# Kernel optimization log

Measured on AMD Instinct MI355X. Metric: run time of the kernel, lower is better.

## Reference

```python
"""Hybrid diffusion / flow-matching backbone: DEPTH interleaved layers over latent tokens with a context prefix.

Layer i uses token mixer (i mod 2): 0 = multi-scale centred pooling mixer (PoolFormer style),
1 = multi-head latent attention (DeepSeek-V3 style, low-rank q and kv, decoupled 2-D axial rotary key).
Each mixer branch carries a SiLU gate path (Mamba-block style) instead of a separate channel mixer.
Sandwich RMSNorm around every sub-layer, adaLN shift/scale/gate from SiLU(c) (latent) or SiLU(c_ctx) (context).
Context tokens share all layer weights, read only context tokens; latent tokens read context + latent.

Inputs:  x (BATCH, SEQ, D_MODEL), c (BATCH, D_MODEL), ctx (BATCH, CTX_LEN, D_MODEL), c_ctx (D_MODEL,), weights.
Output:  latent stream (BATCH, SEQ, D_MODEL).
"""
import jax, jax.numpy as jnp
from jax import lax

D_MODEL = 2048
BATCH = 8
SEQ = 2048
DEPTH = 2

GRID_W = 64
CTX_LEN = 256
N_MIXERS = 2
N_POOL_LAYERS = (DEPTH + N_MIXERS - 1) // N_MIXERS
N_MLA_LAYERS = DEPTH // N_MIXERS
POOL_WIDTH = D_MODEL
POOL_GROUPS = 4
POOL_GROUP_DIM = POOL_WIDTH // POOL_GROUPS
POOL_WINDOWS = (2, 4, 8, 16)
MLA_HEADS = 16
Q_LORA_RANK = 512
KV_LORA_RANK = 512
QK_NOPE_DIM = 128
QK_ROPE_DIM = 64
V_HEAD_DIM = 128
MLA_WIDTH = MLA_HEADS * V_HEAD_DIM
MLA_IN_WIDTH = Q_LORA_RANK + KV_LORA_RANK + QK_ROPE_DIM + MLA_WIDTH
MLA_SCALE = (QK_NOPE_DIM + QK_ROPE_DIM) ** -0.5
ROPE_BASE = 10000.0
Q_BLOCK = 128
NORM_EPS = 1e-6


def rms_norm(x, g):
    xf = x.astype(jnp.float32)
    y = xf * lax.rsqrt(jnp.mean(xf * xf, axis=-1, keepdims=True) + NORM_EPS)
    return (y * g.astype(jnp.float32)).astype(x.dtype)


def centred_multiscale_pool(u):
    """u (B, L, G, Cg): group g averages over a centred window POOL_WINDOWS[g] (valid positions only),
    via prefix sums, minus the token itself."""
    L = u.shape[1]
    uf = u.astype(jnp.float32)
    cs = jnp.concatenate([jnp.zeros_like(uf[:, :1]), jnp.cumsum(uf, axis=1)], axis=1)
    win = jnp.array(POOL_WINDOWS, dtype=jnp.int32)
    left = win // 2
    right = win - 1 - left
    t = jnp.arange(L, dtype=jnp.int32)[:, None]
    hi = jnp.minimum(t + right + 1, L)
    lo = jnp.maximum(t - left, 0)
    g = jnp.arange(POOL_GROUPS, dtype=jnp.int32)[None, :]
    s = cs[:, hi, g] - cs[:, lo, g]
    mean = s / (hi - lo).astype(jnp.float32)[None, :, :, None]
    return (mean - uf).astype(u.dtype)


def pool_branch(h, w_in, w_grp, b_grp, scale, w_out):
    """h (B, L, D) -> (B, L, D). One sequence (context or latent) pooled on its own."""
    B, L, _ = h.shape
    u, gate = jnp.split(h @ w_in, 2, axis=-1)
    p = centred_multiscale_pool(u.reshape(B, L, POOL_GROUPS, POOL_GROUP_DIM))
    p = jnp.einsum('blgc,gcd->blgd', p, w_grp) + b_grp
    y = p.reshape(B, L, POOL_WIDTH) * scale
    return (y * jax.nn.silu(gate)) @ w_out


def axial_rope_tables(L):
    """2-D axial rotary tables for a flattened grid of ROWS x GRID_W tokens: (L, 2, QK_ROPE_DIM//4)."""
    rows = L // GRID_W
    row = jnp.repeat(jnp.arange(rows, dtype=jnp.float32), GRID_W)
    col = jnp.tile(jnp.arange(GRID_W, dtype=jnp.float32), rows)
    n = QK_ROPE_DIM // 4
    freqs = ROPE_BASE ** (-jnp.arange(n, dtype=jnp.float32) / n)
    ang = jnp.stack([row[:, None] * freqs, col[:, None] * freqs], axis=1)
    return jnp.cos(ang), jnp.sin(ang)


def apply_axial_rope(x, cos, sin):
    """x (..., QK_ROPE_DIM): first half rotated by row angle, second half by column angle."""
    xs = x.reshape(x.shape[:-1] + (2, 2, QK_ROPE_DIM // 4))
    x1, x2 = xs[..., 0, :], xs[..., 1, :]
    cos = cos.astype(x.dtype)
    sin = sin.astype(x.dtype)
    out = jnp.stack([x1 * cos - x2 * sin, x1 * sin + x2 * cos], axis=-2)
    return out.reshape(x.shape)


def mla_project(h, w_in, q_norm, kv_norm, w_uq, w_ukv, rope):
    B, L, _ = h.shape
    proj = h @ w_in
    c_q, c_kv, k_r, gate = jnp.split(
        proj, [Q_LORA_RANK, Q_LORA_RANK + KV_LORA_RANK, Q_LORA_RANK + KV_LORA_RANK + QK_ROPE_DIM], axis=-1)
    q = (rms_norm(c_q, q_norm) @ w_uq).reshape(B, L, MLA_HEADS, QK_NOPE_DIM + QK_ROPE_DIM)
    q_nope, q_rope = q[..., :QK_NOPE_DIM], q[..., QK_NOPE_DIM:]
    kv = (rms_norm(c_kv, kv_norm) @ w_ukv).reshape(B, L, MLA_HEADS, QK_NOPE_DIM + V_HEAD_DIM)
    k_nope, v = kv[..., :QK_NOPE_DIM], kv[..., QK_NOPE_DIM:]
    if rope is not None:
        cos, sin = rope
        q_rope = apply_axial_rope(q_rope, cos[:, None], sin[:, None])
        k_r = apply_axial_rope(k_r, cos, sin)
    return q_nope, q_rope, k_nope, k_r, v, gate


def mla_attend(q_nope, q_rope, k_nope, k_rope, v):
    """q (B, Lq, H, .), k_nope/v (B, Lk, H, .), k_rope (B, Lk, R) -> (B, Lq, H, V)."""
    s = (jnp.einsum('bqhd,bkhd->bhqk', q_nope, k_nope)
         + jnp.einsum('bqhr,bkr->bhqk', q_rope, k_rope)).astype(jnp.float32) * MLA_SCALE
    p = jax.nn.softmax(s, axis=-1).astype(v.dtype)
    return jnp.einsum('bhqk,bkhd->bqhd', p, v)


def blocked_mla_attend(q_nope, q_rope, k_nope, k_rope, v):
    """Sweep Q_BLOCK-query blocks; every block sees all keys. Returns (B, L, H*V)."""
    B, L, H, _ = q_nope.shape
    nb = L // Q_BLOCK
    qn = q_nope.reshape(B, nb, Q_BLOCK, H, QK_NOPE_DIM).transpose(1, 0, 2, 3, 4)
    qr = q_rope.reshape(B, nb, Q_BLOCK, H, QK_ROPE_DIM).transpose(1, 0, 2, 3, 4)
    out = lax.map(lambda qb: mla_attend(qb[0], qb[1], k_nope, k_rope, v), (qn, qr))
    return out.transpose(1, 0, 2, 3, 4).reshape(B, L, H * V_HEAD_DIM)


def mla_branch(h_lat, h_ctx, w_in, q_norm, kv_norm, w_uq, w_ukv, w_out, need_ctx_out):
    L = h_lat.shape[1]
    rope = axial_rope_tables(L)
    qn_l, qr_l, kn_l, kr_l, v_l, g_l = mla_project(h_lat, w_in, q_norm, kv_norm, w_uq, w_ukv, rope)
    qn_c, qr_c, kn_c, kr_c, v_c, g_c = mla_project(h_ctx, w_in, q_norm, kv_norm, w_uq, w_ukv, None)
    kn = jnp.concatenate([kn_c, kn_l], axis=1)
    kr = jnp.concatenate([kr_c, kr_l], axis=1)
    v = jnp.concatenate([v_c, v_l], axis=1)
    o_lat = blocked_mla_attend(qn_l, qr_l, kn, kr, v)
    y_lat = (o_lat * jax.nn.silu(g_l)) @ w_out
    if not need_ctx_out:
        return y_lat, None
    B, Lc = h_ctx.shape[:2]
    o_ctx = mla_attend(qn_c, qr_c, kn_c, kr_c, v_c).reshape(B, Lc, MLA_WIDTH)
    y_ctx = (o_ctx * jax.nn.silu(g_c)) @ w_out
    return y_lat, y_ctx


def setup_inputs(seed: int = 0) -> dict:
    key = jax.random.key(seed)
    ks = jax.random.split(key, 20)
    nrm = jax.random.normal
    f32 = jnp.float32
    return {
        "x": nrm(ks[0], (BATCH, SEQ, D_MODEL), f32),
        "c": nrm(ks[1], (BATCH, D_MODEL), f32),
        "ctx": nrm(ks[2], (BATCH, CTX_LEN, D_MODEL), f32),
        "c_ctx": nrm(ks[3], (D_MODEL,), f32),
        "ada_w": nrm(ks[4], (DEPTH, D_MODEL, 3 * D_MODEL), f32) * D_MODEL ** -0.5,
        "ada_b": nrm(ks[5], (DEPTH, 3 * D_MODEL), f32) * 0.01,
        "pre_norm": 1.0 + 0.1 * nrm(ks[6], (DEPTH, D_MODEL), f32),
        "post_norm": 1.0 + 0.1 * nrm(ks[7], (DEPTH, D_MODEL), f32),
        "pool_w_in": nrm(ks[8], (N_POOL_LAYERS, D_MODEL, 2 * POOL_WIDTH), f32) * D_MODEL ** -0.5,
        "pool_w_grp": nrm(ks[9], (N_POOL_LAYERS, POOL_GROUPS, POOL_GROUP_DIM, POOL_GROUP_DIM), f32) * POOL_GROUP_DIM ** -0.5,
        "pool_b_grp": nrm(ks[10], (N_POOL_LAYERS, POOL_GROUPS, POOL_GROUP_DIM), f32) * 0.01,
        "pool_scale": 1.0 + 0.1 * nrm(ks[11], (N_POOL_LAYERS, POOL_WIDTH), f32),
        "pool_w_out": nrm(ks[12], (N_POOL_LAYERS, POOL_WIDTH, D_MODEL), f32) * POOL_WIDTH ** -0.5,
        "mla_w_in": nrm(ks[13], (N_MLA_LAYERS, D_MODEL, MLA_IN_WIDTH), f32) * D_MODEL ** -0.5,
        "mla_q_norm": 1.0 + 0.1 * nrm(ks[14], (N_MLA_LAYERS, Q_LORA_RANK), f32),
        "mla_kv_norm": 1.0 + 0.1 * nrm(ks[15], (N_MLA_LAYERS, KV_LORA_RANK), f32),
        "mla_w_uq": nrm(ks[16], (N_MLA_LAYERS, Q_LORA_RANK, MLA_HEADS * (QK_NOPE_DIM + QK_ROPE_DIM)), f32) * Q_LORA_RANK ** -0.5,
        "mla_w_ukv": nrm(ks[17], (N_MLA_LAYERS, KV_LORA_RANK, MLA_HEADS * (QK_NOPE_DIM + V_HEAD_DIM)), f32) * KV_LORA_RANK ** -0.5,
        "mla_w_out": nrm(ks[18], (N_MLA_LAYERS, MLA_WIDTH, D_MODEL), f32) * MLA_WIDTH ** -0.5,
    }


def reference(x, c, ctx, c_ctx, ada_w, ada_b, pre_norm, post_norm,
              pool_w_in, pool_w_grp, pool_b_grp, pool_scale, pool_w_out,
              mla_w_in, mla_q_norm, mla_kv_norm, mla_w_uq, mla_w_ukv, mla_w_out):
    for i in range(DEPTH):
        last = i == DEPTH - 1
        j = i // N_MIXERS
        is_pool = (i % N_MIXERS) == 0
        need_ctx_out = not last
        need_ctx_in = need_ctx_out or not is_pool
        shift, scale, gate = jnp.split(jax.nn.silu(c) @ ada_w[i] + ada_b[i], 3, axis=-1)
        h_lat = rms_norm(x, pre_norm[i]) * (1 + scale[:, None]) + shift[:, None]
        h_ctx = None
        gate_c = None
        if need_ctx_in:
            shift_c, scale_c, gate_c = jnp.split(jax.nn.silu(c_ctx) @ ada_w[i] + ada_b[i], 3, axis=-1)
            h_ctx = rms_norm(ctx, pre_norm[i]) * (1 + scale_c) + shift_c
        if is_pool:
            y_lat = pool_branch(h_lat, pool_w_in[j], pool_w_grp[j], pool_b_grp[j], pool_scale[j], pool_w_out[j])
            y_ctx = (pool_branch(h_ctx, pool_w_in[j], pool_w_grp[j], pool_b_grp[j], pool_scale[j], pool_w_out[j])
                     if need_ctx_out else None)
        else:
            y_lat, y_ctx = mla_branch(h_lat, h_ctx, mla_w_in[j], mla_q_norm[j], mla_kv_norm[j],
                                      mla_w_uq[j], mla_w_ukv[j], mla_w_out[j], need_ctx_out)
        x = x + gate[:, None] * rms_norm(y_lat, post_norm[i])
        if need_ctx_out:
            ctx = ctx + gate_c * rms_norm(y_ctx, post_norm[i])
    return x
```

## Files before the change

kernel.hip:

```cpp
#include <hip/hip_runtime.h>
#include <hip/hip_cooperative_groups.h>
#include <hip/hip_bf16.h>
#include <cstdio>
#include <cstdint>
namespace cg = cooperative_groups;

#ifndef MK_N_LAUNCHES
#define MK_N_LAUNCHES 1
#endif

#define LAS __attribute__((address_space(3)))
typedef unsigned short bf16_t;
typedef short bf16x8 __attribute__((ext_vector_type(8)));
typedef short s16x4 __attribute__((ext_vector_type(4)));
typedef float f32x4 __attribute__((ext_vector_type(4)));
typedef float f32x2 __attribute__((ext_vector_type(2)));
typedef float f32x16 __attribute__((ext_vector_type(16)));
typedef unsigned u32x4 __attribute__((ext_vector_type(4)));
typedef unsigned u32x2 __attribute__((ext_vector_type(2)));

constexpr int DM = 2048, NB = 8, SEQ = 2048, CTXL = 256;
constexpr int ML = NB * SEQ, MC = NB * CTXL, MT = ML + MC;
constexpr int NMLA = 3328;
constexpr float EPS = 1e-6f;
constexpr float QSCALE = 0.07216878364870322f * 1.4426950408889634f;

constexpr size_t MiB = 1u << 20;
constexpr size_t WS_MOD = 0;
constexpr size_t WS_SSQ = 512 * 1024;
constexpr size_t WS_BAR = 768 * 1024;
constexpr size_t CTL_ZERO_BYTES = 1 * MiB;
constexpr size_t WS_TAB = 1 * MiB;
constexpr size_t WS_WIN = 2 * MiB, WS_WG = 18 * MiB, WS_WOUT = 20 * MiB, WS_WMLA = 28 * MiB, WS_WUQ = 41 * MiB, WS_WUKV = 44 * MiB, WS_WMO = 48 * MiB;
constexpr size_t WS_H = 64 * MiB, WS_SG = 136 * MiB, WS_Z = 208 * MiB, WS_Y = 280 * MiB, WS_U = 352 * MiB, WS_P = 424 * MiB;
constexpr size_t WS_Q = 352 * MiB, WS_CQ = 448 * MiB, WS_CKV = 466 * MiB, WS_KR = 484 * MiB, WS_KN = WS_H, WS_V = WS_Y;
constexpr size_t WS_END = 496 * MiB;

__device__ __forceinline__ unsigned cvt_pk_bf16(float lo, float hi) { unsigned r; asm volatile("v_cvt_pk_bf16_f32 %0, %1, %2" : "=v"(r) : "v"(lo), "v"(hi)); return r; }
__device__ __forceinline__ float bf_lo(unsigned w) { return __uint_as_float(w << 16); }
__device__ __forceinline__ float bf_hi(unsigned w) { return __uint_as_float(w & 0xffff0000u); }
__device__ __forceinline__ float silu_f(float v) { return v * __builtin_amdgcn_rcpf(1.f + __builtin_amdgcn_exp2f(-1.4426950408889634f * v)); }
__device__ __forceinline__ float wave_sum(float v) {
#pragma unroll
    for (int o = 1; o < 64; o <<= 1) v += __shfl_xor(v, o);
    return v;
}

namespace pg8 {
constexpr int BM = 256, BK = 64, HALF = 128, HTB = HALF * BK * 2, STAGE_BYTES = 8 * HTB, NXCD = 8, WGM = 8;
__host__ __device__ __forceinline__ int lds_byte(int r, int c) { const int st = (r >> 4) * 2 + (c >> 5), rr = r & 15, cc = c & 31, ob = rr * 64 + cc * 2; return st * 1024 + (ob ^ (((ob >> 9) & 1) << 5)); }
__host__ __device__ __forceinline__ void stage_rc(int b, int& R, int& C) { const int st = b / 1024, sb = b % 1024, swz = sb ^ (((sb >> 9) & 1) << 5); R = (st >> 1) * 16 + swz / 64; C = (st & 1) * 32 + (swz % 64) / 2; }
__host__ __device__ __forceinline__ int perm32(int rho) { const int n = rho >> 4, i = rho & 15; return 8 * (i >> 2) + 4 * n + (i & 3); }

struct Unit { int pm, pn; };
struct Gemm { const bf16_t* A; const bf16_t* Bt; int M, N, K, lda, ldb, agrp; };

struct StaticOrder {
    int nM, nN, nwg, G, c;
    __host__ __device__ void init(int M, int N, int G_, int c_) { nM = M / BM; nN = N / BM; nwg = nM * nN; G = G_; c = c_; }
    __host__ __device__ bool next(int i, Unit& u) const {
        const long L = (long)i * G + c; if (L >= nwg) return false;
        int wgid = (int)L; { const int q = nwg / NXCD, r = nwg % NXCD, xcd = wgid % NXCD, off = wgid / NXCD; wgid = (xcd < r ? xcd * (q + 1) : r * (q + 1) + (xcd - r) * q) + off; }
        const int nig = WGM * nN, gid = wgid / nig, fm = gid * WGM, gsz = (nM - fm) < WGM ? (nM - fm) : WGM;
        u.pm = fm + ((wgid % nig) % gsz); u.pn = (wgid % nig) / gsz; return true;
    }
};

template <class Epi>
__device__ __forceinline__ void gemm_phase(LAS unsigned char* lds, const Gemm g, const StaticOrder& S, const Epi& E) {
    const int tid = threadIdx.x, wid = __builtin_amdgcn_readfirstlane(tid >> 6), lane = tid & 63, wr = wid >> 2, wc = wid & 3, fr = lane & 15, fq = lane >> 4;
    const int K = g.K, nt = K / BK;
    unsigned voffA[2], voffB[2];
#pragma unroll
    for (int i = 0; i < 2; ++i) { int R, C; stage_rc(tid * 16 + i * 8192, R, C); const int Rb = Epi::PERM ? ((R & ~31) + perm32(R & 31)) : R;
        voffA[i] = (unsigned)(R * g.lda + C) * 2u; voffB[i] = (unsigned)(Rb * g.ldb + C) * 2u; }
    const size_t kstep = (size_t)(BK * 2);
    const size_t hsA = (size_t)HALF * g.lda * 2, hsB = (size_t)HALF * g.ldb * 2;
    const size_t tsA = 2 * hsA, tsB = 2 * hsB;
    const unsigned ldsw = (unsigned)wid * 1024u;
    const int aoff = lds_byte(wr * 64 + fr, fq * 8), boff = lds_byte(wc * 32 + fr, fq * 8);
#define PG8_SA(b, h) (((b) * 2 + (h)) * HTB)
#define PG8_SB(b, h) ((4 + (b) * 2 + (h)) * HTB)
#define PG8_STAGE(bufoff, gbase, voff) do { _Pragma("unroll") for (int _i = 0; _i < 2; ++_i) \
        __builtin_amdgcn_global_load_lds((const unsigned*)((const char*)(gbase) + (voff)[_i]), (LAS unsigned*)(lds + (bufoff) + ldsw + _i * 8192), 16, 0, 0); } while (0)
#define PG8_LDA(dst, b, h) do { _Pragma("unroll") for (int m = 0; m < 4; ++m) _Pragma("unroll") for (int k = 0; k < 2; ++k) dst[m][k] = *(const LAS bf16x8*)(lds + PG8_SA(b, h) + aoff + m * 2048 + k * 1024); } while (0)
#define PG8_LDB(dst, b, h) do { _Pragma("unroll") for (int n = 0; n < 2; ++n) _Pragma("unroll") for (int k = 0; k < 2; ++k) dst[n][k] = *(const LAS bf16x8*)(lds + PG8_SB(b, h) + boff + n * 2048 + k * 1024); } while (0)
#define PG8_MMA(ai, bj, At, Bt) do { __builtin_amdgcn_s_setprio(1); _Pragma("unroll") for (int m = 0; m < 4; ++m) _Pragma("unroll") for (int n = 0; n < 2; ++n) _Pragma("unroll") for (int k = 0; k < 2; ++k) \
        acc[ai][bj][m][n] = __builtin_amdgcn_mfma_f32_16x16x32_bf16(Bt[n][k], At[m][k], acc[ai][bj][m][n], 0, 0, 0); __builtin_amdgcn_s_setprio(0); } while (0)
#define PG8_WAIT_V(n) asm volatile("s_waitcnt vmcnt(" #n ")" ::: "memory")
#define PG8_WAIT_L(n) asm volatile("s_waitcnt lgkmcnt(" #n ")" ::: "memory")
#define PG8_BAR __builtin_amdgcn_s_barrier()
#define PG8_SCHED __builtin_amdgcn_sched_barrier(0)
#define PG8_AOFF(u) ((g.agrp > 0) ? (size_t)((u).pn / g.agrp) * (size_t)K * 2 : (size_t)0)
    Unit cur, nxt; int ui = 0;
    if (!S.next(0, cur)) return;
    f32x4 acc[2][2][4][2];
#pragma unroll
    for (int a = 0; a < 2; ++a)
#pragma unroll
        for (int b = 0; b < 2; ++b)
#pragma unroll
            for (int m = 0; m < 4; ++m)
#pragma unroll
                for (int n = 0; n < 2; ++n) acc[a][b][m][n] = (f32x4){0.f, 0.f, 0.f, 0.f};
    bf16x8 At[4][2], B0[2][2], B1[2][2];
    const char* cA = (const char*)g.A + (size_t)cur.pm * tsA + PG8_AOFF(cur); const char* cB = (const char*)g.Bt + (size_t)cur.pn * tsB;
    PG8_STAGE(PG8_SB(0, 0), cB, voffB); PG8_STAGE(PG8_SB(0, 1), cB + hsB, voffB); PG8_STAGE(PG8_SA(0, 0), cA, voffA); PG8_STAGE(PG8_SA(0, 1), cA + hsA, voffA);
    if (wr == 1) PG8_BAR;
    PG8_WAIT_V(2); PG8_BAR;
    PG8_STAGE(PG8_SB(1, 0), cB + kstep, voffB); PG8_STAGE(PG8_SA(1, 0), cA + kstep, voffA); PG8_STAGE(PG8_SB(1, 1), cB + hsB + kstep, voffB);
    PG8_WAIT_V(6); PG8_BAR;
    for (;;) {
        const bool has_next = S.next(ui + 1, nxt);
        const char* nA = has_next ? (const char*)g.A + (size_t)nxt.pm * tsA + PG8_AOFF(nxt) : cA; const char* nB = has_next ? (const char*)g.Bt + (size_t)nxt.pn * tsB : cB;
        for (int t = 0; t < nt; t += 2) {
            const bool last = (t == nt - 2);
            const char* a1 = cA + (size_t)(t + 1) * kstep;
            const char* a2 = last ? nA : cA + (size_t)(t + 2) * kstep; const char* b2 = last ? nB : cB + (size_t)(t + 2) * kstep;
            const char* a3 = a2 + kstep; const char* b3 = b2 + kstep;
            PG8_LDB(B0, 0, 0); PG8_LDB(B1, 0, 1); PG8_SCHED; PG8_LDA(At, 0, 0); PG8_STAGE(PG8_SA(1, 1), a1 + hsA, voffA);
            PG8_WAIT_V(8); PG8_WAIT_L(0); PG8_BAR; PG8_MMA(0, 0, At, B0); PG8_MMA(0, 1, At, B1); PG8_BAR; PG8_SCHED;
            PG8_LDA(At, 0, 1); PG8_STAGE(PG8_SB(0, 0), b2, voffB); PG8_STAGE(PG8_SB(0, 1), b2 + hsB, voffB); PG8_STAGE(PG8_SA(0, 0), a2, voffA);
            PG8_WAIT_V(8); PG8_WAIT_L(0); PG8_BAR; PG8_MMA(1, 0, At, B0); PG8_MMA(1, 1, At, B1); PG8_BAR; PG8_SCHED;
            PG8_LDB(B0, 1, 0); PG8_LDB(B1, 1, 1); PG8_SCHED; PG8_LDA(At, 1, 0); PG8_STAGE(PG8_SA(0, 1), a2 + hsA, voffA);
            PG8_WAIT_V(8); PG8_WAIT_L(0); PG8_BAR; PG8_MMA(0, 0, At, B0); PG8_MMA(0, 1, At, B1); PG8_BAR; PG8_SCHED;
            PG8_LDA(At, 1, 1); PG8_STAGE(PG8_SB(1, 0), b3, voffB); PG8_STAGE(PG8_SB(1, 1), b3 + hsB, voffB); PG8_STAGE(PG8_SA(1, 0), a3, voffA);
            PG8_WAIT_V(8); PG8_WAIT_L(0); PG8_BAR; PG8_MMA(1, 0, At, B0); PG8_MMA(1, 1, At, B1); PG8_BAR; PG8_SCHED;
        }
        if (wr == 0) PG8_BAR;
        E(acc, cur, wr, wc, fr, fq);
        if (!has_next) break;
#pragma unroll
        for (int a = 0; a < 2; ++a)
#pragma unroll
            for (int b = 0; b < 2; ++b)
#pragma unroll
                for (int m = 0; m < 4; ++m)
#pragma unroll
                    for (int n = 0; n < 2; ++n) acc[a][b][m][n] = (f32x4){0.f, 0.f, 0.f, 0.f};
        cur = nxt; cA = nA; cB = nB; ++ui;
        if (wr == 1) PG8_BAR;
    }
    PG8_WAIT_V(0);
    PG8_BAR;
#undef PG8_SA
#undef PG8_SB
#undef PG8_STAGE
#undef PG8_LDA
#undef PG8_LDB
#undef PG8_MMA
#undef PG8_WAIT_V
#undef PG8_WAIT_L
#undef PG8_BAR
#undef PG8_SCHED
#undef PG8_AOFF
}

__device__ __forceinline__ u32x4 pack8(f32x4 v0, f32x4 v1) { u32x4 w; w.x = cvt_pk_bf16(v0[0], v0[1]); w.y = cvt_pk_bf16(v0[2], v0[3]); w.z = cvt_pk_bf16(v1[0], v1[1]); w.w = cvt_pk_bf16(v1[2], v1[3]); return w; }
__device__ __forceinline__ f32x4 silu4(f32x4 v) { return (f32x4){silu_f(v[0]), silu_f(v[1]), silu_f(v[2]), silu_f(v[3])}; }

struct EpiPlain {
    static constexpr bool PERM = true;
    bf16_t* O; int ldc;
    __device__ __forceinline__ void operator()(const f32x4 (&acc)[2][2][4][2], const Unit& u, int wr, int wc, int fr, int fq) const {
        const int row0 = u.pm * BM + wr * 64 + fr, col0 = u.pn * BM + wc * 32 + 8 * fq;
#pragma unroll
        for (int ai = 0; ai < 2; ++ai)
#pragma unroll
            for (int m = 0; m < 4; ++m) { bf16_t* rowp = O + (size_t)(row0 + ai * HALF + m * 16) * ldc + col0;
#pragma unroll
                for (int bj = 0; bj < 2; ++bj) *(u32x4*)(rowp + bj * HALF) = pack8(acc[ai][bj][m][0], acc[ai][bj][m][1]); }
// ... 196 lines not shown
template <int OFF> __device__ __forceinline__ s16x4 tr_read(int vb) {
  s16x4 r; asm volatile("ds_read_b64_tr_b16 %0, %1 offset:%2" : "=&v"(r) : "v"(vb), "i"(OFF) : "memory"); return r;
}
struct VFrag { s16x4 l0, h0, l1, h1, l2, h2, l3, h3; };
template <int D0> __device__ __forceinline__ void v_read8(VFrag& f, int vb) {
  f.l0 = tr_read<v_rd_off(D0, 0, 0)>(vb); f.h0 = tr_read<v_rd_off(D0, 0, 1)>(vb); f.l1 = tr_read<v_rd_off(D0, 1, 0)>(vb); f.h1 = tr_read<v_rd_off(D0, 1, 1)>(vb);
  f.l2 = tr_read<v_rd_off(D0, 2, 0)>(vb); f.h2 = tr_read<v_rd_off(D0, 2, 1)>(vb); f.l3 = tr_read<v_rd_off(D0, 3, 0)>(vb); f.h3 = tr_read<v_rd_off(D0, 3, 1)>(vb);
}
__device__ __forceinline__ void pv_mma(f32x16& od, const VFrag& f, bf16x8 pa0, bf16x8 pa1, bf16x8 pa2, bf16x8 pa3) {
#define PK(L, H) (bf16x8){L[0], L[1], L[2], L[3], H[0], H[1], H[2], H[3]}
  od = __builtin_amdgcn_mfma_f32_32x32x16_bf16(pa0, PK(f.l0, f.h0), od, 0, 0, 0);
  od = __builtin_amdgcn_mfma_f32_32x32x16_bf16(pa1, PK(f.l1, f.h1), od, 0, 0, 0);
  od = __builtin_amdgcn_mfma_f32_32x32x16_bf16(pa2, PK(f.l2, f.h2), od, 0, 0, 0);
  od = __builtin_amdgcn_mfma_f32_32x32x16_bf16(pa3, PK(f.l3, f.h3), od, 0, 0, 0);
#undef PK
}
__device__ __forceinline__ void pv_d0(f32x16* o, int vb, bf16x8 pa0, bf16x8 pa1, bf16x8 pa2, bf16x8 pa3) {
  VFrag fa, fb;
  v_read8<0>(fa, vb); v_read8<1>(fb, vb);
  asm volatile("s_waitcnt lgkmcnt(8)" ::: "memory"); SBAR(); pv_mma(o[0], fa, pa0, pa1, pa2, pa3); SBAR();
  v_read8<2>(fa, vb);
  asm volatile("s_waitcnt lgkmcnt(8)" ::: "memory"); SBAR(); pv_mma(o[1], fb, pa0, pa1, pa2, pa3); SBAR();
  v_read8<3>(fb, vb);
  asm volatile("s_waitcnt lgkmcnt(8)" ::: "memory"); SBAR(); pv_mma(o[2], fa, pa0, pa1, pa2, pa3); SBAR();
  asm volatile("s_waitcnt lgkmcnt(0)" ::: "memory"); SBAR(); pv_mma(o[3], fb, pa0, pa1, pa2, pa3); SBAR();
}
__device__ __forceinline__ void qkt_pv(f32x16& p0, f32x16& p1, const char* Ks, const bf16x8* qr, const char* Qr, int kbase, f32x16* o, int vb, bf16x8 pa0, bf16x8 pa1, bf16x8 pa2, bf16x8 pa3) {
  p0 = f32x16{}; p1 = f32x16{};
  const char* kb = Ks + kbase;
  bf16x8 k0[4], k1[4]; VFrag fa, fb;
#define KLD(d) do { k0[(d) % 4] = *reinterpret_cast<const bf16x8*>(kb + (d) * 512); k1[(d) % 4] = *reinterpret_cast<const bf16x8*>(kb + 12288 + (d) * 512); } while (0)
  KLD(0); KLD(1); KLD(2);
  __builtin_amdgcn_s_setprio(1);
#pragma unroll
  for (int d0 = 0; d0 < 12; ++d0) {
    if (d0 + 3 < 12) KLD(d0 + 3);
    if (d0 == 10) v_read8<0>(fa, vb);
    const bf16x8 qf = d0 < NQREG ? qr[d0 < NQREG ? d0 : 0] : *reinterpret_cast<const bf16x8*>(Qr + (d0 - NQREG) * 8192);
    p0 = __builtin_amdgcn_mfma_f32_32x32x16_bf16(k0[d0 % 4], qf, p0, 0, 0, 0);
    p1 = __builtin_amdgcn_mfma_f32_32x32x16_bf16(k1[d0 % 4], qf, p1, 0, 0, 0);
    SBAR(); }
#undef KLD
  v_read8<1>(fb, vb);
  asm volatile("s_waitcnt lgkmcnt(8)" ::: "memory"); SBAR(); pv_mma(o[0], fa, pa0, pa1, pa2, pa3); SBAR();
  v_read8<2>(fa, vb);
  asm volatile("s_waitcnt lgkmcnt(8)" ::: "memory"); SBAR(); pv_mma(o[1], fb, pa0, pa1, pa2, pa3); SBAR();
  v_read8<3>(fb, vb);
  asm volatile("s_waitcnt lgkmcnt(8)" ::: "memory"); SBAR(); pv_mma(o[2], fa, pa0, pa1, pa2, pa3); SBAR();
  asm volatile("s_waitcnt lgkmcnt(0)" ::: "memory"); SBAR(); pv_mma(o[3], fb, pa0, pa1, pa2, pa3); SBAR();
  __builtin_amdgcn_s_setprio(0);
}
constexpr int SLOT_K = SHM_K, SLOT_V = SHM_V, RING_BYTES = 3 * (SLOT_K + SLOT_V);
constexpr int NUNITS = NB * 16 * (SEQ / 256);
__device__ __forceinline__ void attn_phase(const bf16_t* __restrict__ Q, const bf16_t* __restrict__ KN, const bf16_t* __restrict__ KR, const bf16_t* __restrict__ V,
                                           const bf16_t* __restrict__ SG, bf16_t* __restrict__ Z, int vcu, int G, char* lds, LAS unsigned char* ldsl) {
  const int tid = threadIdx.x, wid = __builtin_amdgcn_readfirstlane(tid >> 6), lane = tid & 63, r32 = lane & 31, hi = lane >> 5;
  char* K_lds = lds; char* V_lds = lds + 3 * SLOT_K;
  float* wsf = (float*)(lds + RING_BYTES) + wid * 64; float* li_l = wsf; float* al_l = wsf + 32;
  char* Qr = lds + RING_BYTES + NW * 64 * 4 + tid * 16;
  const int vb0 = (int)(uintptr_t)V_lds + v_rd_base(lane);
  const int kbase = ((r32 >> 4) * 384 + (r32 & 15)) * 16 + hi * 256;
  int kofs[6], vofs[4]; bool krope[6];
  const int wq = wid & 3;
#pragma unroll
  for (int i = 0; i < 6; ++i) { const int p = 6 * wq + i, row = (p / 6) * 16 + (lane & 15), chunk = 4 * (p % 6) + (lane >> 4);
    krope[i] = chunk >= 16; kofs[i] = krope[i] ? row * 128 + (chunk - 16) * 16 : row * 4096 + chunk * 16; }
#pragma unroll
  for (int i = 0; i < 4; ++i) { const int B = (4 * wq + i) * 1024 + lane * 16, sub = B >> 9, within = (B & 511) >> 1, kk = (sub >> 2) * 8 + (within >> 5);
    const int k = (kk & ~0xC) | ((kk & 4) << 1) | ((kk & 8) >> 1), c = (sub & 3) * 32 + (within & 31); vofs[i] = k * 4096 + c * 2; }
#define KROW(j, b_) ((j) < 4 ? ML + (b_) * CTXL + (j) * KVBLK : (b_) * SEQ + ((j) - 4) * KVBLK)
#define DMA_K(j, b_, h_, slot) do { const int rb_ = KROW(j, b_); \
    const char* kn_ = (const char*)KN + (size_t)rb_ * 4096 + (h_) * 256; const char* kr_ = (const char*)KR + (size_t)rb_ * 128; \
    _Pragma("unroll") for (int i_ = 0; i_ < 6; ++i_) __builtin_amdgcn_global_load_lds((const unsigned*)((krope[i_] ? kr_ : kn_) + kofs[i_]), (LAS unsigned*)(ldsl + (slot) * SLOT_K + (6 * wq + i_) * 1024), 16, 0, 0); } while (0)
#define DMA_V(j, b_, h_, slot) do { const int rb_ = KROW(j, b_); const char* v_ = (const char*)V + (size_t)rb_ * 4096 + (h_) * 256; \
    _Pragma("unroll") for (int i_ = 0; i_ < 4; ++i_) __builtin_amdgcn_global_load_lds((const unsigned*)(v_ + vofs[i_]), (LAS unsigned*)(ldsl + 3 * SLOT_K + (slot) * SLOT_V + (4 * wq + i_) * 1024), 16, 0, 0); } while (0)
#define TILE_SYNC() do { asm volatile("s_waitcnt vmcnt(0)" ::: "memory"); __syncthreads(); } while (0)
#define RESC(a) do { if (__any((a) < 1.f)) { if (hi == 0) al_l[r32] = (a); asm volatile("s_waitcnt lgkmcnt(0)" ::: "memory"); \
    _Pragma("unroll") for (int d = 0; d < 4; ++d) _Pragma("unroll") for (int r = 0; r < 16; ++r) o[d][r] *= al_l[crow(r, hi)]; } } while (0)
  const int half = wid >> 2;
  const int nun_wg = vcu < NUNITS ? (NUNITS - 1 - vcu) / G + 1 : 0, T = nun_wg * NT;
#define ABAR() do { asm volatile("s_waitcnt lgkmcnt(0)" ::: "memory"); __builtin_amdgcn_s_barrier(); asm volatile("" ::: "memory"); } while (0)
#define VWAIT() asm volatile("s_waitcnt vmcnt(0)" ::: "memory")
#define DMA_TK(t_) do { const int ui_ = (t_) / NT, j_ = (t_) - ui_ * NT, un_ = vcu + ui_ * G; DMA_K(j_, (un_ >> 7), ((un_ >> 3) & 15), ((t_) % 3)); } while (0)
#define DMA_TV(t_) do { const int ui_ = (t_) / NT, j_ = (t_) - ui_ * NT, un_ = vcu + ui_ * G; DMA_V(j_, (un_ >> 7), ((un_ >> 3) & 15), ((t_) % 3)); } while (0)
#define LOADQ(un_) do { const int qb_ = (un_) & 7, h_ = ((un_) >> 3) & 15, b_ = (un_) >> 7; const bf16_t* Qw = Q + (size_t)(b_ * SEQ + qb_ * 256 + wid * QBLK + r32) * 3072 + h_ * 192 + hi * 8; \
    _Pragma("unroll") for (int d0 = 0; d0 < NQREG; ++d0) qr[d0] = *reinterpret_cast<const bf16x8*>(Qw + d0 * 16); \
    _Pragma("unroll") for (int d0 = NQREG; d0 < 12; ++d0) *reinterpret_cast<bf16x8*>(Qr + (d0 - NQREG) * 8192) = *reinterpret_cast<const bf16x8*>(Qw + d0 * 16); } while (0)
#define EPI_PREFETCH(un_) do { const int qb_ = (un_) & 7, h_ = ((un_) >> 3) & 15, b_ = (un_) >> 7; \
    const size_t ob = (size_t)(b_ * SEQ + qb_ * 256 + wid * QBLK + (lane >> 3)) * DM + h_ * 128 + (lane & 7) * 8; \
    _Pragma("unroll") for (int hf = 0; hf < 2; ++hf) _Pragma("unroll") for (int i4 = 0; i4 < 4; ++i4) gv[hf][i4] = *(const u32x4*)(SG + ob + (size_t)(i4 * 8) * DM + hf * 64); } while (0)
#define EPILOGUE(un_) do { const int qb_ = (un_) & 7, h_ = ((un_) >> 3) & 15, b_ = (un_) >> 7; \
    if (hi == 0) li_l[r32] = l_reg; asm volatile("s_waitcnt lgkmcnt(0)" ::: "memory"); \
    const size_t ob = (size_t)(b_ * SEQ + qb_ * 256 + wid * QBLK + (lane >> 3)) * DM + h_ * 128 + (lane & 7) * 8; \
    _Pragma("unroll") for (int hf = 0; hf < 2; ++hf) { \
      _Pragma("unroll") for (int r = 0; r < 16; ++r) { const float rl = __builtin_amdgcn_rcpf(li_l[crow(r, hi)]); \
        _Pragma("unroll") for (int dd = 0; dd < 2; ++dd) epi[crow(r, hi) * 64 + dd * 32 + r32] = (bf16_t)(cvt_pk_bf16(o[hf * 2 + dd][r] * rl, 0.f) & 0xffffu); } \
      asm volatile("s_waitcnt lgkmcnt(0)" ::: "memory"); \
      _Pragma("unroll") for (int i4 = 0; i4 < 4; ++i4) { const u32x4 ov = *(const u32x4*)(epi + (i4 * 8 + (lane >> 3)) * 64 + (lane & 7) * 8); \
        const size_t gi = ob + (size_t)(i4 * 8) * DM + hf * 64; const u32x4 gvv = gv[hf][i4]; u32x4 zv; \
        zv.x = cvt_pk_bf16(bf_lo(ov.x) * bf_lo(gvv.x), bf_hi(ov.x) * bf_hi(gvv.x)); zv.y = cvt_pk_bf16(bf_lo(ov.y) * bf_lo(gvv.y), bf_hi(ov.y) * bf_hi(gvv.y)); \
        zv.z = cvt_pk_bf16(bf_lo(ov.z) * bf_lo(gvv.z), bf_hi(ov.z) * bf_hi(gvv.z)); zv.w = cvt_pk_bf16(bf_lo(ov.w) * bf_lo(gvv.w), bf_hi(ov.w) * bf_hi(gvv.w)); \
        *(u32x4*)(Z + gi) = zv; } \
      asm volatile("s_waitcnt lgkmcnt(0)" ::: "memory"); } } while (0)
  bf16_t* epi = (bf16_t*)(lds + RING_BYTES + NW * 64 * 4 + SHM_QR + wid * 4096);
  if (T > 0) {
    float m_reg = -1e30f, l_reg = 0, mn, al; f32x16 o[4] = {}; bf16x8 qr[NQREG]; f32x16 p0, p1; bf16x8 pa0, pa1, pa2, pa3; u32x4 gv[2][4];
    if (half == 1) { DMA_TK(0); DMA_TK(1); } else { DMA_TV(0); DMA_TV(1); }
    LOADQ(vcu);
    VWAIT(); __syncthreads();
    if (half == 1) ABAR();
    int slot = 0, pslot = 2, t = 0;
#define SEG_S() do { const bool vis_ = (half == 0) && t >= 1 && t + 1 < T; \
      if (half == 1) { if (t + 2 < T) DMA_TK(t + 2); } else if (vis_) DMA_TV(t + 1); \
      partialSM(p0, p1, m_reg, mn, al); RESC(al); finishSM(p0, p1, al, l_reg, pa0, pa1, pa2, pa3); \
      if (half == 0) { if (vis_) asm volatile("s_waitcnt vmcnt(4)" ::: "memory"); else VWAIT(); } \
      SBAR(); ABAR(); pslot = slot; slot = slot == 2 ? 0 : slot + 1; ++t; } while (0)
    for (int ui = 0; ui < nun_wg; ++ui) {
      SBAR();
      if (ui > 0) {
        EPI_PREFETCH(vcu + (ui - 1) * G);
        pv_d0(o, vb0 + pslot * SLOT_V, pa0, pa1, pa2, pa3);
        EPILOGUE(vcu + (ui - 1) * G);
        m_reg = -1e30f; l_reg = 0;
#pragma unroll
        for (int d = 0; d < 4; ++d) o[d] = f32x16{};
      }
      qkt(p0, p1, K_lds + slot * SLOT_K, qr, Qr, kbase);
      if (half == 1) VWAIT();
      SBAR(); ABAR();
      SEG_S();
      for (int j = 1; j < NT; ++j) {
        SBAR();
        qkt_pv(p0, p1, K_lds + slot * SLOT_K, qr, Qr, kbase, o, vb0 + pslot * SLOT_V, pa0, pa1, pa2, pa3);
        if (j == NT - 1 && ui + 1 < nun_wg) LOADQ(vcu + (ui + 1) * G);
        if (half == 1) VWAIT();
        SBAR(); ABAR();
        SEG_S();
      }
    }
#undef SEG_S
    EPI_PREFETCH(vcu + (nun_wg - 1) * G);
    pv_d0(o, vb0 + pslot * SLOT_V, pa0, pa1, pa2, pa3);
    EPILOGUE(vcu + (nun_wg - 1) * G);
    if (half == 0) ABAR();
  }
  asm volatile("s_waitcnt vmcnt(0)" ::: "memory"); __syncthreads();
#undef ABAR
#undef VWAIT
#undef DMA_TK
#undef DMA_TV
#undef LOADQ
#undef EPILOGUE
#undef EPI_PREFETCH
#undef KROW
#undef DMA_K
#undef DMA_V
// ... 205 lines not shown
#define PHASE_MASK 0xFFF
#endif
#define IN(k) (((PHASE_MASK >> (k)) & 1) && lo <= (k) && (k) < hi)
#ifndef DBL_MASK
#define DBL_MASK 0
#endif

#define SEAM(k) do { if (IN(k) && IN((k) + 1)) xcd_barrier(bar); } while (0)
    if (args.ph_hi > 4096) grid.sync();
    volatile LAS unsigned* MISC = (volatile LAS unsigned*)(F.lds + MISC_OFF);
    if (F.tid < 16) MISC[F.tid] = 0u;
    __syncthreads();
    XcdBarrier bar; bar.bar = (unsigned*)(args.ws + WS_BAR); bar.x = 0; bar.st = MISC;
    if (hi - lo > 1) bar = xcd_barrier_post((unsigned*)(args.ws + WS_BAR), MISC);
    const float* x = args.in[0]; const float* c = args.in[1]; const float* ctx = args.in[2]; const float* c_ctx = args.in[3];
    const float* ada_w = args.in[4]; const float* ada_b = args.in[5]; const float* pre_norm = args.in[6]; const float* post_norm = args.in[7];
    float* mod = (float*)(ws + WS_MOD); float* ssq = (float*)(ws + WS_SSQ); f32x2* tab = (f32x2*)(ws + WS_TAB);
    bf16_t* WIN = (bf16_t*)(ws + WS_WIN); bf16_t* WG = (bf16_t*)(ws + WS_WG); bf16_t* WOUT = (bf16_t*)(ws + WS_WOUT); bf16_t* WMLA = (bf16_t*)(ws + WS_WMLA);
    bf16_t* WUQ = (bf16_t*)(ws + WS_WUQ); bf16_t* WUKV = (bf16_t*)(ws + WS_WUKV); bf16_t* WMO = (bf16_t*)(ws + WS_WMO);
    bf16_t* H = (bf16_t*)(ws + WS_H); bf16_t* SG = (bf16_t*)(ws + WS_SG); bf16_t* Z = (bf16_t*)(ws + WS_Z); bf16_t* Y = (bf16_t*)(ws + WS_Y);
    bf16_t* U = (bf16_t*)(ws + WS_U); bf16_t* P = (bf16_t*)(ws + WS_P); bf16_t* Q = (bf16_t*)(ws + WS_Q); bf16_t* CQ = (bf16_t*)(ws + WS_CQ);
    bf16_t* CKV = (bf16_t*)(ws + WS_CKV); bf16_t* KR = (bf16_t*)(ws + WS_KR); bf16_t* KN = (bf16_t*)(ws + WS_KN); bf16_t* V = (bf16_t*)(ws + WS_V);
    const int NTHR = F.G * NWAVES * 64;
#define FRESH() int gtid; do { int t_ = threadIdx.x; asm volatile("" : "+v"(t_)); F.tid = t_; F.lane = t_ & 63; gtid = blockIdx.x * (NWAVES * 64) + t_; (void)gtid; } while (0)

    if (IN(0)) { FRESH();
        LAS float* scr = (LAS float*)(F.lds + F.wave * 16384);
        constexpr int I_GEMV = 2 * 32 * 24;
        if (F.G == 256) {
            if (F.wave < 3) gemv_item(c, c_ctx, ada_w, ada_b, mod, (int)blockIdx.x * 3 + F.wave, F.lane);
            const int b0 = (int)blockIdx.x * 26 + (F.wave < 3 ? F.wave * 2 : 6 + (F.wave - 3) * 4);
            tr_run(args, 0, b0, 1, F.lane, scr, b0 + (F.wave < 3 ? 2 : 4));
        } else {
            for (int it = F.gw; it < I_GEMV; it += F.NGW) gemv_item(c, c_ctx, ada_w, ada_b, mod, it, F.lane);
            tr_run(args, 0, F.gw, F.NGW, F.lane, scr); tr_run(args, 1, F.gw, F.NGW, F.lane, scr); tr_run(args, 2, F.gw, F.NGW, F.lane, scr);
        }
        for (int i = gtid; i < (NMLA - 3136) * DM / 8; i += NTHR) *(u32x4*)(WMLA + (size_t)3136 * DM + (size_t)i * 8) = (u32x4){0u, 0u, 0u, 0u};
        if (gtid < 1024) { const int pos = gtid >> 4, i = gtid & 15; const float fr = powf(10000.f, -(float)i / 16.f); const float ang = (float)pos * fr; float sn, cs; sincosf(ang, &sn, &cs); tab[gtid] = (f32x2){cs, sn}; }
    }
    SEAM(0);
    if (IN(1)) { FRESH();
        for (int row0 = F.gw * 3; row0 < MT; row0 += F.NGW * 3) {
            f32x4 v[3][8];
#pragma unroll
            for (int q = 0; q < 3; ++q) { const int row = row0 + q; const float* src = row < ML ? x + (size_t)row * DM : ctx + (size_t)(row - ML) * DM; load_row_f32(src, F.lane, v[q]); }
#pragma unroll
            for (int q = 0; q < 3; ++q) { const int row = row0 + q; const int r = row < ML ? row / SEQ : 8;
                const float rstd = __builtin_amdgcn_rsqf(sumsq8(v[q]) * (1.f / DM) + EPS);
                modulate_store(v[q], rstd, pre_norm, mod + (size_t)r * 6144, H + (size_t)row * DM, F.lane); }
        }
    }
    SEAM(1);
    if (IN(2)) {
        pg8::Gemm g{H, WIN, MT, 4096, DM, DM, DM, 0}; pg8::StaticOrder S; S.init(MT, 4096, F.G, (int)blockIdx.x);
        pg8::EpiPoolIn E{U, SG};
        pg8::gemm_phase<pg8::EpiPoolIn>(F.lds, g, S, E);
        if (F.G == 256 && (int)blockIdx.x >= 128)
            tr_run(args, 1, ((int)blockIdx.x - 128) * NWAVES + F.wave, 128 * NWAVES, threadIdx.x & 63, (LAS float*)(F.lds + F.wave * 16384));
    }
    SEAM(2);
    if (IN(3)) { FRESH();
        for (int item = gtid; item < (MT / 8) * 256; item += NTHR) {
            const int cc = item & 255, row0 = (item >> 8) * 8;
            int base, L; if (row0 < ML) { base = row0 & ~(SEQ - 1); L = SEQ; } else { base = ML + ((row0 - ML) & ~(CTXL - 1)); L = CTXL; }
            const int t0 = row0 - base, gidx = cc >> 6;
            const bf16_t* Ub = U + (size_t)base * DM + cc * 8; bf16_t* Pb = P + (size_t)base * DM + cc * 8;
            switch (gidx) {
                case 0: pool_chunk<2>(Ub, Pb, t0, L); break;
                case 1: pool_chunk<4>(Ub, Pb, t0, L); break;
                case 2: pool_chunk<8>(Ub, Pb, t0, L); break;
                default: pool_chunk<16>(Ub, Pb, t0, L); break;
            }
        }
    }
    SEAM(3);
    if (IN(4)) {
        pg8::Gemm g{P, WG, MT, DM, 512, DM, 512, 2}; pg8::StaticOrder S; S.init(MT, DM, F.G, (int)blockIdx.x);
        pg8::EpiGrp E{SG, Z, args.in[10], args.in[11]};
        pg8::gemm_phase<pg8::EpiGrp>(F.lds, g, S, E);
    }
    SEAM(4);
    if (IN(5)) {
        pg8::Gemm g{Z, WOUT, MT, DM, DM, DM, DM, 0}; pg8::StaticOrder S; S.init(MT, DM, F.G, (int)blockIdx.x);
        pg8::EpiPlain E{Y, DM};
        pg8::gemm_phase<pg8::EpiPlain>(F.lds, g, S, E);
        if (F.G == 256 && (int)blockIdx.x >= 64) {
            const int lb = (int)blockIdx.x - 64;
            if (F.wave < 4) gemv_item(c, c_ctx, ada_w, ada_b, mod, 768 + lb * 4 + F.wave, threadIdx.x & 63);
            else tr_run(args, 2, lb * 4 + (F.wave - 4), 192 * 4, threadIdx.x & 63, (LAS float*)(F.lds + F.wave * 16384));
        }
    }
    SEAM(5);
    if (IN(6)) { FRESH();
        for (int row0 = F.gw * 3; row0 < MT; row0 += F.NGW * 3) {
            f32x4 v[3][8]; u32x2 yw[3][8];
#pragma unroll
            for (int q = 0; q < 3; ++q) { const int row = row0 + q; const float* src = row < ML ? x + (size_t)row * DM : ctx + (size_t)(row - ML) * DM; load_row_f32(src, F.lane, v[q]);
                const bf16_t* yr = Y + (size_t)row * DM;
#pragma unroll
                for (int j = 0; j < 8; ++j) yw[q][j] = *(const u32x2*)(yr + 4 * F.lane + 256 * j); }
#pragma unroll
            for (int q = 0; q < 3; ++q) { const int row = row0 + q; const bool lat = row < ML; const int r = lat ? row / SEQ : 8;
                float sy = 0.f;
#pragma unroll
                for (int j = 0; j < 8; ++j) { const float a = bf_lo(yw[q][j].x), b = bf_hi(yw[q][j].x), c2 = bf_lo(yw[q][j].y), d = bf_hi(yw[q][j].y); sy += (a * a + b * b) + (c2 * c2 + d * d); }
                const float rsy = __builtin_amdgcn_rsqf(wave_sum(sy) * (1.f / DM) + EPS);
                const float* m0 = mod + (size_t)r * 6144;
#pragma unroll
                for (int j = 0; j < 8; ++j) { const int col = 4 * F.lane + 256 * j; const f32x4 gt = *(const f32x4*)(m0 + 2 * DM + col), pn = *(const f32x4*)(post_norm + col);
                    const f32x4 y4 = (f32x4){bf_lo(yw[q][j].x), bf_hi(yw[q][j].x), bf_lo(yw[q][j].y), bf_hi(yw[q][j].y)};
                    v[q][j] = v[q][j] + gt * (y4 * rsy * pn);
                    if (lat) *(f32x4*)(args.out + (size_t)row * DM + col) = v[q][j]; }
                const float rstd = __builtin_amdgcn_rsqf(sumsq8(v[q]) * (1.f / DM) + EPS);
                modulate_store(v[q], rstd, pre_norm + DM, mod + (size_t)(9 + r) * 6144, H + (size_t)row * DM, F.lane); }
        }
    }
    SEAM(6);
    if (IN(7)) {
        pg8::Gemm g{H, WMLA, MT, NMLA, DM, DM, DM, 0}; pg8::StaticOrder S; S.init(MT, NMLA, F.G, (int)blockIdx.x);
        pg8::EpiMlaIn E{CQ, CKV, KR, SG, ssq, tab};
        pg8::gemm_phase<pg8::EpiMlaIn>(F.lds, g, S, E);
    }
    SEAM(7);
    if (IN(8)) {
        { pg8::Gemm g{CQ, WUQ, ML, 3072, 512, 512, 512, 0}; pg8::StaticOrder S; S.init(ML, 3072, F.G, (int)blockIdx.x);
          pg8::EpiQ E{Q, ssq, tab};
          pg8::gemm_phase<pg8::EpiQ>(F.lds, g, S, E); }
        { pg8::Gemm g{CKV, WUKV, MT, 4096, 512, 512, 512, 0}; pg8::StaticOrder S; S.init(MT, 4096, F.G, (int)blockIdx.x);
          pg8::EpiKV E{KN, V, ssq + MT};
          pg8::gemm_phase<pg8::EpiKV>(F.lds, g, S, E); }
    }
    SEAM(8);
    if (IN(9)) {
        const int bx = blockIdx.x, vcu = (F.G % 8 == 0) ? (bx % 8) * (F.G / 8) + bx / 8 : bx;
        att::attn_phase(Q, KN, KR, V, SG, Z, vcu, F.G, (char*)lds, F.lds);
    }
    SEAM(9);
    if (IN(10)) {
        pg8::Gemm g{Z, WMO, ML, DM, DM, DM, DM, 0}; pg8::StaticOrder S; S.init(ML, DM, F.G, (int)blockIdx.x);
        pg8::EpiPlain E{Y, DM};
        pg8::gemm_phase<pg8::EpiPlain>(F.lds, g, S, E);
    }
    SEAM(10);
    if (IN(11)) { FRESH();
        for (int row0 = F.gw * 2; row0 < ML; row0 += F.NGW * 2) {
            f32x4 v[2][8]; u32x2 yw[2][8];
#pragma unroll
            for (int q = 0; q < 2; ++q) { const int row = row0 + q; load_row_f32(args.out + (size_t)row * DM, F.lane, v[q]);
                const bf16_t* yr = Y + (size_t)row * DM;
#pragma unroll
                for (int j = 0; j < 8; ++j) yw[q][j] = *(const u32x2*)(yr + 4 * F.lane + 256 * j); }
#pragma unroll
            for (int q = 0; q < 2; ++q) { const int row = row0 + q; const int r = row / SEQ;
                float sy = 0.f;
#pragma unroll
                for (int j = 0; j < 8; ++j) { const float a = bf_lo(yw[q][j].x), b = bf_hi(yw[q][j].x), c2 = bf_lo(yw[q][j].y), d = bf_hi(yw[q][j].y); sy += (a * a + b * b) + (c2 * c2 + d * d); }
                const float rsy = __builtin_amdgcn_rsqf(wave_sum(sy) * (1.f / DM) + EPS);
                const float* m1 = mod + (size_t)(9 + r) * 6144;
#pragma unroll
                for (int j = 0; j < 8; ++j) { const int col = 4 * F.lane + 256 * j; const f32x4 gt = *(const f32x4*)(m1 + 2 * DM + col), pn = *(const f32x4*)(post_norm + DM + col);
                    const f32x4 y4 = (f32x4){bf_lo(yw[q][j].x), bf_hi(yw[q][j].x), bf_lo(yw[q][j].y), bf_hi(yw[q][j].y)};
                    *(f32x4*)(args.out + (size_t)row * DM + col) = v[q][j] + gt * (y4 * rsy * pn); }
            }
        }
    }
#undef IN
#undef SEAM
}

extern "C" void kernel_launch(void* const* d_in, const int* in_sizes, int n_in, void* d_out, int out_size, void* d_ws, size_t ws_size, hipStream_t stream) {
    static int grid = 0;
    if (grid == 0) {
        if (n_in != 19 || out_size != ML * DM || ws_size < WS_END) { fprintf(stderr, "kernel_launch: unexpected shapes (n_in %d out %d ws %zu)\n", n_in, out_size, ws_size); grid = -1; return; }
        int dev = 0, cus = 0, per_cu = 0;
        hipGetDevice(&dev); hipDeviceGetAttribute(&cus, hipDeviceAttributeMultiprocessorCount, dev);
        if (hipFuncSetAttribute((const void*)mk_fwd, hipFuncAttributeMaxDynamicSharedMemorySize, LDS_BYTES) != hipSuccess) { fprintf(stderr, "kernel_launch: hipFuncSetAttribute failed\n"); grid = -1; return; }
        hipOccupancyMaxActiveBlocksPerMultiprocessor(&per_cu, (const void*)mk_fwd, NWAVES * 64, LDS_BYTES);
        (void)hipGetLastError();
        if (per_cu < 1) per_cu = 1;
        grid = cus * 1;
        (void)per_cu;
    }
    if (grid < 0) return;
    hipMemsetAsync((char*)d_ws, 0, CTL_ZERO_BYTES, stream);
    Args a{};
    for (int i = 0; i < 19; ++i) a.in[i] = (const float*)d_in[i];
    a.out = (float*)d_out; a.ws = (unsigned char*)d_ws;
#if MK_N_LAUNCHES == 1
    a.ph_lo = 0; a.ph_hi = N_PHASES;
    void* kargs[] = {&a};
    hipError_t e = hipLaunchCooperativeKernel((const void*)mk_fwd, dim3(grid), dim3(NWAVES * 64), kargs, LDS_BYTES, stream);
    if (e != hipSuccess) fprintf(stderr, "cooperative launch failed: %s (grid %d)\n", hipGetErrorString(e), grid);
#else
    for (int p = 0; p < N_PHASES; ++p) for (int rep = 0; rep < (((DBL_MASK >> p) & 1) ? 2 : 1); ++rep) { a.ph_lo = p; a.ph_hi = p + 1; hipLaunchKernelGGL(mk_fwd, dim3(grid), dim3(NWAVES * 64), LDS_BYTES, stream, a); }
#endif
}
```

Measured before the change: 1.674 ms.

## Keep mid-layer residual in bf16 and write attention output into Q buffer

The attention phase now writes its gated output in place into the Q buffer, at each head's first 128 columns of the 192-wide slot. The out-projection GEMM reads its A operand from Q with row stride 3072 and a new per-k-pair stride (apair). This frees the Z buffer, which now holds the residual stream between layers as bf16 instead of writing and re-reading the fp32 output. The aim is to halve the bytes moved for that intermediate residual. The cost is rounding the residual to bf16 and a strided, non-contiguous A access pattern in the out-projection GEMM.

After: 1.673 ms. No clear change (-0.0%).

```diff
diff --git a/kernel.hip b/kernel.hip
--- a/kernel.hip
+++ b/kernel.hip
@@ -53,7 +53,7 @@
 __host__ __device__ __forceinline__ int perm32(int rho) { const int n = rho >> 4, i = rho & 15; return 8 * (i >> 2) + 4 * n + (i & 3); }
 
 struct Unit { int pm, pn; };
-struct Gemm { const bf16_t* A; const bf16_t* Bt; int M, N, K, lda, ldb, agrp; };
+struct Gemm { const bf16_t* A; const bf16_t* Bt; int M, N, K, lda, ldb, agrp, apair; };
 
 struct StaticOrder {
     int nM, nN, nwg, G, c;
@@ -75,6 +75,7 @@
     for (int i = 0; i < 2; ++i) { int R, C; stage_rc(tid * 16 + i * 8192, R, C); const int Rb = Epi::PERM ? ((R & ~31) + perm32(R & 31)) : R;
         voffA[i] = (unsigned)(R * g.lda + C) * 2u; voffB[i] = (unsigned)(Rb * g.ldb + C) * 2u; }
     const size_t kstep = (size_t)(BK * 2);
+    const size_t pairA = g.apair ? (size_t)g.apair : 2 * kstep;
     const size_t hsA = (size_t)HALF * g.lda * 2, hsB = (size_t)HALF * g.ldb * 2;
     const size_t tsA = 2 * hsA, tsB = 2 * hsB;
     const unsigned ldsw = (unsigned)wid * 1024u;
@@ -115,8 +116,8 @@
         const char* nA = has_next ? (const char*)g.A + (size_t)nxt.pm * tsA + PG8_AOFF(nxt) : cA; const char* nB = has_next ? (const char*)g.Bt + (size_t)nxt.pn * tsB : cB;
         for (int t = 0; t < nt; t += 2) {
             const bool last = (t == nt - 2);
-            const char* a1 = cA + (size_t)(t + 1) * kstep;
-            const char* a2 = last ? nA : cA + (size_t)(t + 2) * kstep; const char* b2 = last ? nB : cB + (size_t)(t + 2) * kstep;
+            const char* a1 = cA + (size_t)(t >> 1) * pairA + kstep;
+            const char* a2 = last ? nA : cA + (size_t)((t >> 1) + 1) * pairA; const char* b2 = last ? nB : cB + (size_t)(t + 2) * kstep;
             const char* a3 = a2 + kstep; const char* b3 = b2 + kstep;
             PG8_LDB(B0, 0, 0); PG8_LDB(B1, 0, 1); PG8_SCHED; PG8_LDA(At, 0, 0); PG8_STAGE(PG8_SA(1, 1), a1 + hsA, voffA);
             PG8_WAIT_V(8); PG8_WAIT_L(0); PG8_BAR; PG8_MMA(0, 0, At, B0); PG8_MMA(0, 1, At, B1); PG8_BAR; PG8_SCHED;
@@ -419,7 +420,7 @@
 }
 constexpr int SLOT_K = SHM_K, SLOT_V = SHM_V, RING_BYTES = 3 * (SLOT_K + SLOT_V);
 constexpr int NUNITS = NB * 16 * (SEQ / 256);
-__device__ __forceinline__ void attn_phase(const bf16_t* __restrict__ Q, const bf16_t* __restrict__ KN, const bf16_t* __restrict__ KR, const bf16_t* __restrict__ V,
+__device__ __forceinline__ void attn_phase(const bf16_t* Q, const bf16_t* __restrict__ KN, const bf16_t* __restrict__ KR, const bf16_t* __restrict__ V,
                                            const bf16_t* __restrict__ SG, bf16_t* __restrict__ Z, int vcu, int G, char* lds, LAS unsigned char* ldsl) {
   const int tid = threadIdx.x, wid = __builtin_amdgcn_readfirstlane(tid >> 6), lane = tid & 63, r32 = lane & 31, hi = lane >> 5;
   char* K_lds = lds; char* V_lds = lds + 3 * SLOT_K;
@@ -464,11 +465,12 @@
         _Pragma("unroll") for (int dd = 0; dd < 2; ++dd) epi[crow(r, hi) * 64 + dd * 32 + r32] = (bf16_t)(cvt_pk_bf16(o[hf * 2 + dd][r] * rl, 0.f) & 0xffffu); } \
       asm volatile("s_waitcnt lgkmcnt(0)" ::: "memory"); \
       _Pragma("unroll") for (int i4 = 0; i4 < 4; ++i4) { const u32x4 ov = *(const u32x4*)(epi + (i4 * 8 + (lane >> 3)) * 64 + (lane & 7) * 8); \
-        const size_t gi = ob + (size_t)(i4 * 8) * DM + hf * 64; const u32x4 gvv = gv[hf][i4]; u32x4 zv; \
+        const size_t gi = (size_t)(b_ * SEQ + qb_ * 256 + wid * QBLK + (lane >> 3) + i4 * 8) * 3072 + h_ * 192 + (lane & 7) * 8 + hf * 64; const u32x4 gvv = gv[hf][i4]; u32x4 zv; \
         zv.x = cvt_pk_bf16(bf_lo(ov.x) * bf_lo(gvv.x), bf_hi(ov.x) * bf_hi(gvv.x)); zv.y = cvt_pk_bf16(bf_lo(ov.y) * bf_lo(gvv.y), bf_hi(ov.y) * bf_hi(gvv.y)); \
         zv.z = cvt_pk_bf16(bf_lo(ov.z) * bf_lo(gvv.z), bf_hi(ov.z) * bf_hi(gvv.z)); zv.w = cvt_pk_bf16(bf_lo(ov.w) * bf_lo(gvv.w), bf_hi(ov.w) * bf_hi(gvv.w)); \
-        *(u32x4*)(Z + gi) = zv; } \
+        *(u32x4*)(Zq + gi) = zv; } \
       asm volatile("s_waitcnt lgkmcnt(0)" ::: "memory"); } } while (0)
+  bf16_t* Zq = const_cast<bf16_t*>(Q);
   bf16_t* epi = (bf16_t*)(lds + RING_BYTES + NW * 64 * 4 + SHM_QR + wid * 4096);
   if (T > 0) {
     float m_reg = -1e30f, l_reg = 0, mn, al; f32x16 o[4] = {}; bf16x8 qr[NQREG]; f32x16 p0, p1; bf16x8 pa0, pa1, pa2, pa3; u32x4 gv[2][4];
@@ -780,7 +782,7 @@
     }
     SEAM(1);
     if (IN(2)) {
-        pg8::Gemm g{H, WIN, MT, 4096, DM, DM, DM, 0}; pg8::StaticOrder S; S.init(MT, 4096, F.G, (int)blockIdx.x);
+        pg8::Gemm g{H, WIN, MT, 4096, DM, DM, DM, 0, 0}; pg8::StaticOrder S; S.init(MT, 4096, F.G, (int)blockIdx.x);
         pg8::EpiPoolIn E{U, SG};
         pg8::gemm_phase<pg8::EpiPoolIn>(F.lds, g, S, E);
         if (F.G == 256 && (int)blockIdx.x >= 128)
@@ -803,13 +805,13 @@
     }
     SEAM(3);
     if (IN(4)) {
-        pg8::Gemm g{P, WG, MT, DM, 512, DM, 512, 2}; pg8::StaticOrder S; S.init(MT, DM, F.G, (int)blockIdx.x);
+        pg8::Gemm g{P, WG, MT, DM, 512, DM, 512, 2, 0}; pg8::StaticOrder S; S.init(MT, DM, F.G, (int)blockIdx.x);
         pg8::EpiGrp E{SG, Z, args.in[10], args.in[11]};
         pg8::gemm_phase<pg8::EpiGrp>(F.lds, g, S, E);
     }
     SEAM(4);
     if (IN(5)) {
-        pg8::Gemm g{Z, WOUT, MT, DM, DM, DM, DM, 0}; pg8::StaticOrder S; S.init(MT, DM, F.G, (int)blockIdx.x);
+        pg8::Gemm g{Z, WOUT, MT, DM, DM, DM, DM, 0, 0}; pg8::StaticOrder S; S.init(MT, DM, F.G, (int)blockIdx.x);
         pg8::EpiPlain E{Y, DM};
         pg8::gemm_phase<pg8::EpiPlain>(F.lds, g, S, E);
         if (F.G == 256 && (int)blockIdx.x >= 64) {
@@ -838,23 +840,23 @@
                 for (int j = 0; j < 8; ++j) { const int col = 4 * F.lane + 256 * j; const f32x4 gt = *(const f32x4*)(m0 + 2 * DM + col), pn = *(const f32x4*)(post_norm + col);
                     const f32x4 y4 = (f32x4){bf_lo(yw[q][j].x), bf_hi(yw[q][j].x), bf_lo(yw[q][j].y), bf_hi(yw[q][j].y)};
                     v[q][j] = v[q][j] + gt * (y4 * rsy * pn);
-                    if (lat) *(f32x4*)(args.out + (size_t)row * DM + col) = v[q][j]; }
+                    if (lat) { u32x2 xw; xw.x = cvt_pk_bf16(v[q][j][0], v[q][j][1]); xw.y = cvt_pk_bf16(v[q][j][2], v[q][j][3]); *(u32x2*)(Z + (size_t)row * DM + col) = xw; } }
                 const float rstd = __builtin_amdgcn_rsqf(sumsq8(v[q]) * (1.f / DM) + EPS);
                 modulate_store(v[q], rstd, pre_norm + DM, mod + (size_t)(9 + r) * 6144, H + (size_t)row * DM, F.lane); }
         }
     }
     SEAM(6);
     if (IN(7)) {
-        pg8::Gemm g{H, WMLA, MT, NMLA, DM, DM, DM, 0}; pg8::StaticOrder S; S.init(MT, NMLA, F.G, (int)blockIdx.x);
+        pg8::Gemm g{H, WMLA, MT, NMLA, DM, DM, DM, 0, 0}; pg8::StaticOrder S; S.init(MT, NMLA, F.G, (int)blockIdx.x);
         pg8::EpiMlaIn E{CQ, CKV, KR, SG, ssq, tab};
         pg8::gemm_phase<pg8::EpiMlaIn>(F.lds, g, S, E);
     }
     SEAM(7);
     if (IN(8)) {
-        { pg8::Gemm g{CQ, WUQ, ML, 3072, 512, 512, 512, 0}; pg8::StaticOrder S; S.init(ML, 3072, F.G, (int)blockIdx.x);
+        { pg8::Gemm g{CQ, WUQ, ML, 3072, 512, 512, 512, 0, 0}; pg8::StaticOrder S; S.init(ML, 3072, F.G, (int)blockIdx.x);
           pg8::EpiQ E{Q, ssq, tab};
           pg8::gemm_phase<pg8::EpiQ>(F.lds, g, S, E); }
-        { pg8::Gemm g{CKV, WUKV, MT, 4096, 512, 512, 512, 0}; pg8::StaticOrder S; S.init(MT, 4096, F.G, (int)blockIdx.x);
+        { pg8::Gemm g{CKV, WUKV, MT, 4096, 512, 512, 512, 0, 0}; pg8::StaticOrder S; S.init(MT, 4096, F.G, (int)blockIdx.x);
           pg8::EpiKV E{KN, V, ssq + MT};
           pg8::gemm_phase<pg8::EpiKV>(F.lds, g, S, E); }
     }
@@ -865,7 +867,7 @@
     }
     SEAM(9);
     if (IN(10)) {
-        pg8::Gemm g{Z, WMO, ML, DM, DM, DM, DM, 0}; pg8::StaticOrder S; S.init(ML, DM, F.G, (int)blockIdx.x);
+          pg8::Gemm g{Q, WMO, ML, DM, DM, 3072, DM, 0, 384}; pg8::StaticOrder S; S.init(ML, DM, F.G, (int)blockIdx.x);
         pg8::EpiPlain E{Y, DM};
         pg8::gemm_phase<pg8::EpiPlain>(F.lds, g, S, E);
     }
@@ -874,7 +876,9 @@
         for (int row0 = F.gw * 2; row0 < ML; row0 += F.NGW * 2) {
             f32x4 v[2][8]; u32x2 yw[2][8];
 #pragma unroll
-            for (int q = 0; q < 2; ++q) { const int row = row0 + q; load_row_f32(args.out + (size_t)row * DM, F.lane, v[q]);
+            for (int q = 0; q < 2; ++q) { const int row = row0 + q;
+#pragma unroll
+                for (int j = 0; j < 8; ++j) { const u32x2 xw = *(const u32x2*)(Z + (size_t)row * DM + 4 * F.lane + 256 * j); v[q][j] = (f32x4){bf_lo(xw.x), bf_hi(xw.x), bf_lo(xw.y), bf_hi(xw.y)}; }
                 const bf16_t* yr = Y + (size_t)row * DM;
 #pragma unroll
                 for (int j = 0; j < 8; ++j) yw[q][j] = *(const u32x2*)(yr + 4 * F.lane + 256 * j); }
```
